# Kernel optimization log

Measured on AMD Instinct MI355X. Metric: run time of the kernel, lower is better.

## Reference

```python
"""Two-layer bidirectional hybrid encoder trunk (parallel gated branches).

Inputs: x (BATCH, SEQ, D_MODEL) float32 plus learned parameters (per-layer tensors stacked on a leading DEPTH axis).
Output: (BATCH, SEQ, D_MODEL).

16 learned meta tokens are prepended (positions 0..15). Each layer: RMSNorm -> one combined input projection whose
columns feed three parallel token mixers plus their SiLU gate paths plus the per-branch sigmoid merge gates:
  A) Hyena order-2 gated two-sided long convolution (implicit filters, FFT convolution, width-3 short convs)
  B) FNet Fourier mixing: real part of the 2-D DFT over (positions, group channels), 4 channel groups
  C) 2-D neighbourhood attention on the 64-wide token grid (min(8,ROWS) x 16 window, 2-D relative bias)
     plus the 16 meta tokens as always-visible keys
Each branch output * SiLU(gate) -> projection to D_MODEL -> * sigmoid(merge gate) -> sum -> output projection -> residual.
A final RMSNorm is applied and the meta tokens are dropped.
"""
import math
import numpy as np
import jax
import jax.numpy as jnp
from jax import lax

D_MODEL = 2048
BATCH = 1
SEQ = 16384
DEPTH = 2

N_META = 16
GRID_W = 64
C_HY = 1024
HY_ORDER = 2
HY_EMB = 33
HY_HID = 64
SHORT_K = 3
C_FN = 1024
FN_GROUPS = 4
C_NA = 1024
NA_HEADS = 16
NA_HEAD_DIM = C_NA // NA_HEADS
NA_KH_MAX = 8
NA_KW = 16
NA_QB = 16
NA_KU = 32
N_BRANCH = 3
EPS = 1e-6
NEG_INF = -1e30
SPLIT_SIZES = ((HY_ORDER + 1) * C_HY, C_HY, C_FN, C_FN, 3 * C_NA, C_NA, N_BRANCH * D_MODEL)
N_IN = sum(SPLIT_SIZES)


def rmsnorm(x, g):
    xf = x.astype(jnp.float32)
    y = xf * lax.rsqrt(jnp.mean(xf * xf, axis=-1, keepdims=True) + EPS)
    return (y * g.astype(jnp.float32)).astype(x.dtype)


def short_conv(x, w, b):
    L = x.shape[1]
    p = SHORT_K // 2
    xp = jnp.pad(x, ((0, 0), (p, p), (0, 0)))
    y = xp[:, 0:L] * w[0]
    for j in range(1, SHORT_K):
        y = y + xp[:, j:j + L] * w[j]
    return y + b


def hyena_filters(L, w1, b1, w2, b2, w3, b3, w4, freq, decay):
    f32 = jnp.float32
    t = jnp.linspace(0.0, 1.0, L, dtype=f32)[:, None]
    bands = (HY_EMB - 1) // 2
    w = 2.0 * math.pi * jnp.arange(L, dtype=f32)[:, None] / L
    f = jnp.linspace(1e-4, bands - 1, bands, dtype=f32)[None, :]
    z = jnp.concatenate([t, jnp.cos(f * w), -jnp.sin(f * w)], axis=-1)
    fr = freq.astype(f32)
    h = jnp.sin(fr * (z @ w1.astype(f32) + b1.astype(f32)))
    h = jnp.sin(fr * (h @ w2.astype(f32) + b2.astype(f32)))
    h = jnp.sin(fr * (h @ w3.astype(f32) + b3.astype(f32)))
    h = (h @ w4.astype(f32)).reshape(L, HY_ORDER, 2, C_HY)
    h = h * jnp.exp(-t[:, :, None, None] * jnp.abs(decay.astype(f32)))
    hf = h[:, :, 0]
    hb = h[:, :, 1]
    k = jnp.concatenate([hf, jnp.zeros((1, HY_ORDER, C_HY), f32), hb[1:][::-1]], axis=0)
    return jnp.fft.rfft(k, axis=0)


def fftconv(v, kf, skip):
    L = v.shape[1]
    vf = jnp.fft.rfft(v.astype(jnp.float32), n=2 * L, axis=1)
    y = jnp.fft.irfft(vf * kf[None], n=2 * L, axis=1)[:, :L]
    return y + v.astype(jnp.float32) * skip.astype(jnp.float32)


def hyena_mixer(u, x1, x2, kf, skip):
    z = fftconv(u, kf[:, 0], skip[0])
    z = x1.astype(jnp.float32) * z
    z = fftconv(z, kf[:, 1], skip[1])
    z = x2.astype(jnp.float32) * z
    return z.astype(u.dtype)


def fourier_mixer(xb):
    B, L, C = xb.shape
    xg = xb.astype(jnp.float32).reshape(B, L, FN_GROUPS, C // FN_GROUPS)
    y = jnp.fft.fft2(xg, axes=(1, 3), norm='ortho').real
    return y.reshape(B, L, C).astype(xb.dtype)


def na_tables(rows):
    kh = min(NA_KH_MAX, rows)
    rs = np.clip(np.arange(rows) - kh // 2, 0, rows - kh)
    cs = np.clip(np.arange(GRID_W) - NA_KW // 2, 0, GRID_W - NA_KW)
    ncb = GRID_W // NA_QB
    cu = np.clip(np.arange(ncb) * NA_QB - NA_KW // 2, 0, GRID_W - NA_KU)
    col_idx = cu[:, None] + np.arange(NA_KU)[None, :]
    qcol = np.arange(ncb)[:, None] * NA_QB + np.arange(NA_QB)[None, :]
    kcol = col_idx[:, None, :]
    qcs = cs[qcol][:, :, None]
    mask = (kcol >= qcs) & (kcol < qcs + NA_KW)
    dc_idx = np.clip(kcol - qcol[:, :, None] + NA_KW - 1, 0, 2 * NA_KW - 2)
    return kh, rs, col_idx, mask, dc_idx


def neighborhood_attention(q, k, v, rpb, meta_bias):
    B, Lt, _ = q.shape
    n = Lt - N_META
    rows = n // GRID_W
    kh, rs, col_idx, mask, dc_idx = na_tables(rows)
    H, dh = NA_HEADS, NA_HEAD_DIM
    scale = dh ** -0.5
    f32 = jnp.float32

    def heads(t):
        return t.reshape(B, Lt, H, dh).transpose(0, 2, 1, 3)

    qh, kh_, vh = heads(q), heads(k), heads(v)
    q_m, k_m, v_m = qh[:, :, :N_META], kh_[:, :, :N_META], vh[:, :, :N_META]

    def grid(t):
        return t[:, :, N_META:].reshape(B, H, rows, GRID_W, dh)

    q_g, k_g, v_g = grid(qh), grid(kh_), grid(vh)
    mb = meta_bias.astype(f32)
    rpb32 = rpb.astype(f32)

    s_m = jnp.einsum('bhqd,bhmd->bhqm', q_m, k_m).astype(f32) * scale + mb[None, :, None, :]
    o_m = jnp.einsum('bhqm,bhmd->bhqd', jax.nn.softmax(s_m, axis=-1).astype(v.dtype), v_m)

    ncb = GRID_W // NA_QB

    def row(args):
        q_r, r, r0 = args
        kb = lax.dynamic_slice_in_dim(k_g, r0, kh, axis=2)[:, :, :, col_idx]
        vb = lax.dynamic_slice_in_dim(v_g, r0, kh, axis=2)[:, :, :, col_idx]
        qb = q_r.reshape(B, H, ncb, NA_QB, dh)
        s_g = jnp.einsum('bhnqd,bhrnkd->bhnqrk', qb, kb).astype(f32) * scale
        dr = r0 + jnp.arange(kh, dtype=jnp.int32) - r + (NA_KH_MAX - 1)
        bias = jnp.take(rpb32, dr, axis=1)[:, :, dc_idx]
        s_g = s_g + bias.transpose(0, 2, 3, 1, 4)[None]
        s_g = jnp.where(mask[:, :, None, :], s_g, NEG_INF)
        s_x = jnp.einsum('bhnqd,bhmd->bhnqm', qb, k_m).astype(f32) * scale + mb[None, :, None, None, :]
        s = jnp.concatenate([s_g.reshape(B, H, ncb, NA_QB, kh * NA_KU), s_x], axis=-1)
        p = jax.nn.softmax(s, axis=-1).astype(v.dtype)
        p_g = p[..., :kh * NA_KU].reshape(B, H, ncb, NA_QB, kh, NA_KU)
        p_x = p[..., kh * NA_KU:]
        o = jnp.einsum('bhnqrk,bhrnkd->bhnqd', p_g, vb) + jnp.einsum('bhnqm,bhmd->bhnqd', p_x, v_m)
        return o.reshape(B, H, GRID_W, dh)

    o_rows = lax.map(row, (jnp.moveaxis(q_g, 2, 0), jnp.arange(rows, dtype=jnp.int32),
                           jnp.asarray(rs, dtype=jnp.int32)))
    o_g = jnp.moveaxis(o_rows, 0, 2).reshape(B, H, n, dh)
    o = jnp.concatenate([o_m, o_g], axis=2)
    return o.transpose(0, 2, 1, 3).reshape(B, Lt, C_NA)


def mixer_layer(h, norm_g, w_in, conv_w, conv_b, w1, b1, w2, b2, w3, b3, w4, freq, decay, skip,
                rpb, meta_bias, w_a, w_b, w_c, w_out):
    L = h.shape[1]
    xn = rmsnorm(h, norm_g)
    z = xn @ w_in
    idx = [int(i) for i in np.cumsum(SPLIT_SIZES)[:-1]]
    hy_in, hy_gate, fn_in, fn_gate, qkv, na_gate, merge = jnp.split(z, idx, axis=-1)
    hy_in = short_conv(hy_in, conv_w, conv_b)
    u, x1, x2 = jnp.split(hy_in, HY_ORDER + 1, axis=-1)
    kf = hyena_filters(L, w1, b1, w2, b2, w3, b3, w4, freq, decay)
    y_a = hyena_mixer(u, x1, x2, kf, skip) * jax.nn.silu(hy_gate)
    y_b = fourier_mixer(fn_in) * jax.nn.silu(fn_gate)
    q, k, v = jnp.split(qkv, 3, axis=-1)
    y_c = neighborhood_attention(q, k, v, rpb, meta_bias) * jax.nn.silu(na_gate)
    g_a, g_b, g_c = jnp.split(jax.nn.sigmoid(merge), N_BRANCH, axis=-1)
    m = g_a * (y_a @ w_a) + g_b * (y_b @ w_b) + g_c * (y_c @ w_c)
    return h + m @ w_out


def setup_inputs(seed: int = 0) -> dict:
    key = jax.random.key(seed)
    ks = jax.random.split(key, 24)

    def nrm(k, shape, std):
        return std * jax.random.normal(k, shape, jnp.float32)

    L = SEQ + N_META
    decay0 = jnp.linspace(math.log(1e-2) / 1.5, math.log(1e-2) / 0.3, C_HY, dtype=jnp.float32)
    return {
        'x': nrm(ks[0], (BATCH, SEQ, D_MODEL), 1.0),
        'meta_tokens': nrm(ks[1], (N_META, D_MODEL), 1.0),
        'norm_g': 1.0 + nrm(ks[2], (DEPTH, D_MODEL), 0.02),
        'w_in': nrm(ks[3], (DEPTH, D_MODEL, N_IN), D_MODEL ** -0.5),
        'hy_conv_w': nrm(ks[4], (DEPTH, SHORT_K, (HY_ORDER + 1) * C_HY), SHORT_K ** -0.5),
        'hy_conv_b': nrm(ks[5], (DEPTH, (HY_ORDER + 1) * C_HY), 0.02),
        'hy_flt_w1': nrm(ks[6], (DEPTH, HY_EMB, HY_HID), HY_EMB ** -0.5),
        'hy_flt_b1': nrm(ks[7], (DEPTH, HY_HID), 0.1),
        'hy_flt_w2': nrm(ks[8], (DEPTH, HY_HID, HY_HID), HY_HID ** -0.5),
        'hy_flt_b2': nrm(ks[9], (DEPTH, HY_HID), 0.1),
        'hy_flt_w3': nrm(ks[10], (DEPTH, HY_HID, HY_HID), HY_HID ** -0.5),
        'hy_flt_b3': nrm(ks[11], (DEPTH, HY_HID), 0.1),
        'hy_flt_w4': nrm(ks[12], (DEPTH, HY_HID, HY_ORDER * 2 * C_HY), 0.5 * L ** -0.5),
        'hy_flt_freq': 1.0 + nrm(ks[13], (DEPTH, HY_HID), 0.1),
        'hy_decay': jnp.broadcast_to(decay0, (DEPTH, HY_ORDER, 2, C_HY)) + nrm(ks[14], (DEPTH, HY_ORDER, 2, C_HY), 0.1),
        'hy_skip': nrm(ks[15], (DEPTH, HY_ORDER, C_HY), 0.5),
        'na_rpb': nrm(ks[16], (DEPTH, NA_HEADS, 2 * NA_KH_MAX - 1, 2 * NA_KW - 1), 0.1),
        'na_meta_bias': nrm(ks[17], (DEPTH, NA_HEADS, N_META), 0.1),
        'w_branch_a': nrm(ks[18], (DEPTH, C_HY, D_MODEL), C_HY ** -0.5),
        'w_branch_b': nrm(ks[19], (DEPTH, C_FN, D_MODEL), C_FN ** -0.5),
        'w_branch_c': nrm(ks[20], (DEPTH, C_NA, D_MODEL), C_NA ** -0.5),
        'w_out': nrm(ks[21], (DEPTH, D_MODEL, D_MODEL), D_MODEL ** -0.5),
        'final_g': 1.0 + nrm(ks[22], (D_MODEL,), 0.02),
    }


def reference(x, meta_tokens, norm_g, w_in, hy_conv_w, hy_conv_b, hy_flt_w1, hy_flt_b1, hy_flt_w2,
              hy_flt_b2, hy_flt_w3, hy_flt_b3, hy_flt_w4, hy_flt_freq, hy_decay, hy_skip, na_rpb,
              na_meta_bias, w_branch_a, w_branch_b, w_branch_c, w_out, final_g):
    B = x.shape[0]
    meta = jnp.broadcast_to(meta_tokens[None].astype(x.dtype), (B, N_META, D_MODEL))
    h = jnp.concatenate([meta, x], axis=1)
    for i in range(DEPTH):
        h = mixer_layer(h, norm_g[i], w_in[i], hy_conv_w[i], hy_conv_b[i],
                        hy_flt_w1[i], hy_flt_b1[i], hy_flt_w2[i], hy_flt_b2[i], hy_flt_w3[i], hy_flt_b3[i],
                        hy_flt_w4[i], hy_flt_freq[i], hy_decay[i], hy_skip[i],
                        na_rpb[i], na_meta_bias[i], w_branch_a[i], w_branch_b[i], w_branch_c[i], w_out[i])
    return rmsnorm(h, final_g)[:, N_META:]
```

## Files before the change

### kernel.hip

```cpp
#include <hip/hip_runtime.h>
#include <hip/hip_cooperative_groups.h>
#include <cstdio>
namespace cg = cooperative_groups;

#define LAS __attribute__((address_space(3)))
typedef unsigned short bf16_t;
typedef short bf16x8 __attribute__((ext_vector_type(8)));
typedef float f32x4 __attribute__((ext_vector_type(4)));
typedef unsigned u32x4 __attribute__((ext_vector_type(4)));
typedef unsigned u32x2 __attribute__((ext_vector_type(2)));

constexpr int L_TOK = 16400, LP = 16640, DM = 2048, NIN = 16384, NMETA = 16, NMAIN = 16384;
constexpr int FN1 = 164, FN2 = 100, FN1P = 192, PROWS = FN2 * FN1P;
constexpr int NTHREADS = 512, LDS_BYTES = 155648;

constexpr size_t SZ_H = (size_t)LP * DM * 4, SZ_XN = (size_t)LP * DM * 2, SZ_XNP = (size_t)PROWS * DM * 2;
constexpr size_t OFF_H = 0;
constexpr size_t OFF_XN = OFF_H + SZ_H;
constexpr size_t OFF_XNP = OFF_XN + SZ_XN;
constexpr size_t OFF_A1 = OFF_XN;
constexpr size_t SZ_A1 = (size_t)FN1 * 1024 * 2 * 128 * 2;
constexpr size_t OFF_HYOUT = OFF_A1 + SZ_A1;
constexpr size_t SZ_HYOUT = (size_t)1024 * LP * 2;
static_assert(OFF_HYOUT + SZ_HYOUT <= OFF_XNP + SZ_XNP, "alias overflow");
constexpr size_t OFF_WT = OFF_XNP + SZ_XNP;
constexpr size_t OFF_WEFF = OFF_WT + (size_t)NIN * DM * 2;
constexpr size_t OFF_WA = OFF_WEFF + (size_t)2048 * 2048 * 2;
constexpr size_t SZ_WBR = (size_t)2048 * 1024 * 2;
constexpr size_t OFF_WO = OFF_WA + 3 * SZ_WBR;
constexpr size_t OFF_HYIN = OFF_WO + (size_t)2048 * 2048 * 2;
constexpr size_t OFF_GATE = OFF_HYIN + (size_t)3072 * LP * 2;
constexpr size_t SZ_GATE = (size_t)LP * 1024 * 2;
constexpr size_t OFF_QKV = OFF_GATE + 3 * SZ_GATE;
constexpr size_t OFF_MERGE = OFF_QKV + (size_t)LP * 3072 * 2;
constexpr size_t OFF_ZT = OFF_MERGE + (size_t)LP * 6144 * 2;
constexpr size_t SZ_ZT = (size_t)2048 * PROWS * 2;
constexpr size_t OFF_M = OFF_ZT;
static_assert(SZ_XN <= SZ_ZT, "alias overflow");
constexpr size_t OFF_FA = OFF_ZT + SZ_ZT;
constexpr size_t OFF_FB = OFF_FA + (size_t)512 * 384 * 2;
constexpr size_t OFF_H3 = OFF_FB + (size_t)FN1 * 256 * 256 * 2;
constexpr size_t WS_END = OFF_H3 + (size_t)2 * L_TOK * 64 * 4;
constexpr size_t HS_HEO = 0, HS_Z2 = 131328, HS_G2 = HS_Z2 + 65792, HSW_STRIDE = HS_G2 + 65792;
constexpr size_t FILT_BYTES = (size_t)L_TOK * 2, HSD_STRIDE = 393728;
constexpr size_t WS_END2 = WS_END + 256 * HSW_STRIDE;
static_assert(HSD_STRIDE >= 12 * FILT_BYTES && HSD_STRIDE * 256 <= (size_t)NMAIN * DM * 4, "scratch overflow");

struct Params {
    const float* x; const float* meta; const float* norm_g; const float* w_in; const float* conv_w; const float* conv_b;
    const float* f_w1; const float* f_b1; const float* f_w2; const float* f_b2; const float* f_w3; const float* f_b3; const float* f_w4;
    const float* f_freq; const float* decay; const float* skip; const float* rpb; const float* meta_bias;
    const float* w_a; const float* w_b; const float* w_c; const float* w_out; const float* final_g;
    float* out; unsigned char* ws;
};

__device__ __forceinline__ int opaque_tid() { int t = threadIdx.x; asm volatile("" : "+v"(t)); return t; }
__device__ __forceinline__ float bf2f(bf16_t b) { return __uint_as_float(((unsigned)b) << 16); }
__device__ __forceinline__ bf16_t f2bf(float f) { unsigned u = __float_as_uint(f); u += 0x7FFFu + ((u >> 16) & 1u); return (bf16_t)(u >> 16); }
__device__ __forceinline__ unsigned cvt_pk_bf16(float lo, float hi) { unsigned r; asm volatile("v_cvt_pk_bf16_f32 %0, %1, %2" : "=v"(r) : "v"(lo), "v"(hi)); return r; }
__device__ __forceinline__ float lo_bf(unsigned u) { return __uint_as_float(u << 16); }
__device__ __forceinline__ float hi_bf(unsigned u) { return __uint_as_float(u & 0xffff0000u); }
__device__ __forceinline__ float silu_f(float v) { return v * __builtin_amdgcn_rcpf(1.0f + __expf(-v)); }
__device__ __forceinline__ float sigm_f(float v) { return __builtin_amdgcn_rcpf(1.0f + __expf(-v)); }
__device__ __forceinline__ float wave_sum(float v) {
#pragma unroll
    for (int o = 32; o >= 1; o >>= 1) v += __shfl_xor(v, o);
    return v;
}

namespace pg8 {
constexpr int BM = 256, BK = 64, HALF = 128, HTB = HALF * BK * 2, STAGE_BYTES = 8 * HTB;
__device__ __forceinline__ int lds_byte(int r, int c) { const int st = (r >> 4) * 2 + (c >> 5), rr = r & 15, cc = c & 31, ob = rr * 64 + cc * 2; return st * 1024 + (ob ^ (((ob >> 9) & 1) << 5)); }
__device__ __forceinline__ void stage_rc(int b, int& R, int& C) { const int st = b / 1024, sb = b % 1024, swz = sb ^ (((sb >> 9) & 1) << 5); R = (st >> 1) * 16 + swz / 64; C = (st & 1) * 32 + (swz % 64) / 2; }
__device__ __forceinline__ int perm32(int rho) { const int n = rho >> 4, i = rho & 15; return 8 * (i >> 2) + 4 * n + (i & 3); }

struct Unit { int pm, pn, aux; size_t offA, offB; };
struct Gemm { const char* base; int lda, ldb, nt, ksplit; long jumpA, jumpB; };

__device__ __forceinline__ void tile_map(int wgid, int nM, int nN, int& pm, int& pn) {
    const int nwg = nM * nN;
    { const int q = nwg / 8, r = nwg % 8, xcd = wgid % 8, off = wgid / 8; wgid = (xcd < r ? xcd * (q + 1) : r * (q + 1) + (xcd - r) * q) + off; }
    const int nig = 8 * nN, gid = wgid / nig, fm = gid * 8, gsz = (nM - fm) < 8 ? (nM - fm) : 8;
    pm = fm + ((wgid % nig) % gsz); pn = (wgid % nig) / gsz;
}

template <class Epi, class Sched>
__device__ __forceinline__ void gemm_phase(LAS unsigned char* lds, const Gemm g, const Sched& S, const Epi& E) {
    const int tid = opaque_tid(), wid = __builtin_amdgcn_readfirstlane(tid >> 6), lane = tid & 63, wr = wid >> 2, wc = wid & 3, fr = lane & 15, fq = lane >> 4;
    const int nt = g.nt;
    unsigned voffA[2], voffB[2];
#pragma unroll
    for (int i = 0; i < 2; ++i) { int R, C; stage_rc(tid * 16 + i * 8192, R, C); const int Rb = (R & ~31) + perm32(R & 31);
        voffA[i] = (unsigned)(R * g.lda + C) * 2u; voffB[i] = (unsigned)(Rb * g.ldb + C) * 2u; }
    const size_t kstep = (size_t)(BK * 2);
    const size_t hstepA = (size_t)HALF * g.lda * 2, hstepB = (size_t)HALF * g.ldb * 2;
    const unsigned ldsw = (unsigned)wid * 1024u;
    const int aoff = lds_byte(wr * 64 + fr, fq * 8), boff = lds_byte(wc * 32 + fr, fq * 8);
#define PG8_KA(p, t) ((p) + (size_t)(t) * kstep + ((t) >= g.ksplit ? g.jumpA : 0l))
#define PG8_KB(p, t) ((p) + (size_t)(t) * kstep + ((t) >= g.ksplit ? g.jumpB : 0l))
#define PG8_SA(b, h) (((b) * 2 + (h)) * HTB)
#define PG8_SB(b, h) ((4 + (b) * 2 + (h)) * HTB)
#define PG8_STAGE(bufoff, gbase, voff) do { _Pragma("unroll") for (int _i = 0; _i < 2; ++_i) \
        __builtin_amdgcn_global_load_lds((const unsigned*)((const char*)(gbase) + (voff)[_i]), (LAS unsigned*)(lds + (bufoff) + ldsw + _i * 8192), 16, 0, 0); } while (0)
#define PG8_LDA(dst, b, h) do { _Pragma("unroll") for (int m = 0; m < 4; ++m) _Pragma("unroll") for (int k = 0; k < 2; ++k) dst[m][k] = *(const LAS bf16x8*)(lds + PG8_SA(b, h) + aoff + m * 2048 + k * 1024); } while (0)
#define PG8_LDB(dst, b, h) do { _Pragma("unroll") for (int n = 0; n < 2; ++n) _Pragma("unroll") for (int k = 0; k < 2; ++k) dst[n][k] = *(const LAS bf16x8*)(lds + PG8_SB(b, h) + boff + n * 2048 + k * 1024); } while (0)
#define PG8_MMA(ai, bj, At, Bt) do { __builtin_amdgcn_s_setprio(1); _Pragma("unroll") for (int m = 0; m < 4; ++m) _Pragma("unroll") for (int n = 0; n < 2; ++n) _Pragma("unroll") for (int k = 0; k < 2; ++k) \
        acc[ai][bj][m][n] = __builtin_amdgcn_mfma_f32_16x16x32_bf16(Bt[n][k], At[m][k], acc[ai][bj][m][n], 0, 0, 0); __builtin_amdgcn_s_setprio(0); } while (0)
#define PG8_WAIT_V(n) asm volatile("s_waitcnt vmcnt(" #n ")" ::: "memory")
#define PG8_WAIT_L(n) asm volatile("s_waitcnt lgkmcnt(" #n ")" ::: "memory")
#define PG8_BAR __builtin_amdgcn_s_barrier()
#define PG8_SCHED __builtin_amdgcn_sched_barrier(0)
    Unit cur, nxt; int ui = 0;
    if (!S.next(0, cur)) return;
    f32x4 acc[2][2][4][2];
#pragma unroll
    for (int a = 0; a < 2; ++a)
#pragma unroll
        for (int b = 0; b < 2; ++b)
#pragma unroll
            for (int m = 0; m < 4; ++m)
#pragma unroll
                for (int n = 0; n < 2; ++n) acc[a][b][m][n] = (f32x4){0.f, 0.f, 0.f, 0.f};
    bf16x8 At[4][2], B0[2][2], B1[2][2];
    const char* cA = g.base + cur.offA; const char* cB = g.base + cur.offB;
    PG8_STAGE(PG8_SB(0, 0), cB, voffB); PG8_STAGE(PG8_SA(0, 0), cA, voffA); PG8_STAGE(PG8_SB(0, 1), cB + hstepB, voffB); PG8_STAGE(PG8_SA(0, 1), cA + hstepA, voffA);
    if (wr == 1) PG8_BAR;
    PG8_WAIT_V(4); PG8_BAR;
    PG8_STAGE(PG8_SB(1, 0), PG8_KB(cB, 1), voffB); PG8_STAGE(PG8_SA(1, 0), PG8_KA(cA, 1), voffA); PG8_STAGE(PG8_SB(1, 1), PG8_KB(cB, 1) + hstepB, voffB);
    PG8_WAIT_V(6); PG8_BAR;
    for (;;) {
        const bool has_next = S.next(ui + 1, nxt);
        const char* nA = has_next ? g.base + nxt.offA : cA; const char* nB = has_next ? g.base + nxt.offB : cB;
        for (int t = 0; t < nt; t += 2) {
            const bool last = (t == nt - 2);
            const char* a1 = PG8_KA(cA, t + 1);
            const char* a2 = last ? nA : PG8_KA(cA, t + 2); const char* b2 = last ? nB : PG8_KB(cB, t + 2);
            const char* a3 = last ? PG8_KA(nA, 1) : PG8_KA(cA, t + 3); const char* b3 = last ? PG8_KB(nB, 1) : PG8_KB(cB, t + 3);
            PG8_LDB(B0, 0, 0); PG8_SCHED; PG8_LDA(At, 0, 0); PG8_STAGE(PG8_SA(1, 1), a1 + hstepA, voffA);
            PG8_WAIT_L(8); PG8_BAR; PG8_WAIT_L(0); PG8_MMA(0, 0, At, B0); PG8_BAR; PG8_SCHED;
            PG8_LDB(B1, 0, 1); PG8_STAGE(PG8_SB(0, 0), b2, voffB);
            PG8_BAR; PG8_WAIT_L(0); PG8_MMA(0, 1, At, B1); PG8_BAR;
            PG8_LDA(At, 0, 1); PG8_STAGE(PG8_SA(0, 0), a2, voffA);
            PG8_BAR; PG8_WAIT_L(0); PG8_MMA(1, 0, At, B0); PG8_BAR; PG8_SCHED;
            PG8_STAGE(PG8_SB(0, 1), b2 + hstepB, voffB);
            PG8_WAIT_V(6); PG8_BAR; PG8_MMA(1, 1, At, B1); PG8_BAR;
            PG8_LDB(B0, 1, 0); PG8_SCHED; PG8_LDA(At, 1, 0); PG8_STAGE(PG8_SA(0, 1), a2 + hstepA, voffA);
            PG8_WAIT_L(8); PG8_BAR; PG8_WAIT_L(0); PG8_MMA(0, 0, At, B0); PG8_BAR; PG8_SCHED;
            PG8_LDB(B1, 1, 1); PG8_STAGE(PG8_SB(1, 0), b3, voffB);
            PG8_BAR; PG8_WAIT_L(0); PG8_MMA(0, 1, At, B1); PG8_BAR;
            PG8_LDA(At, 1, 1); PG8_STAGE(PG8_SA(1, 0), a3, voffA);
            PG8_BAR; PG8_WAIT_L(0); PG8_MMA(1, 0, At, B0); PG8_BAR; PG8_SCHED;
            PG8_STAGE(PG8_SB(1, 1), b3 + hstepB, voffB);
            PG8_WAIT_V(6); PG8_BAR; PG8_MMA(1, 1, At, B1); PG8_BAR;
        }
        E(acc, cur, wr, wc, fr, fq);
        if (!has_next) break;
#pragma unroll
        for (int a = 0; a < 2; ++a)
#pragma unroll
            for (int b = 0; b < 2; ++b)
#pragma unroll
                for (int m = 0; m < 4; ++m)
#pragma unroll
                    for (int n = 0; n < 2; ++n) acc[a][b][m][n] = (f32x4){0.f, 0.f, 0.f, 0.f};
        cur = nxt; cA = nA; cB = nB; ++ui;
    }
    PG8_WAIT_V(0);
    if (wr == 0) PG8_BAR;
    PG8_BAR;
#undef PG8_KA
#undef PG8_KB
#undef PG8_SA
#undef PG8_SB
#undef PG8_STAGE
#undef PG8_LDA
#undef PG8_LDB
#undef PG8_MMA
#undef PG8_WAIT_V
#undef PG8_WAIT_L
#undef PG8_BAR
#undef PG8_SCHED
}
}
using pg8::Unit; using pg8::Gemm;
#define ACC_T const f32x4 (&acc)[2][2][4][2]

enum { K_TOK = 0, K_HYIN = 1, K_F0 = 2, K_FNA = 3, K_FNB = 4, K_BR = 5, K_OUT = 6, K_IN = 7 };
struct SchedAny {
    int kind, G, c;
    __device__ __forceinline__ bool next(int i, Unit& u) const {
        const long Lx = (long)i * G + c;
        switch (kind) {
        case K_IN: {
            if (Lx < 3120) { int pn; pg8::tile_map((int)Lx, 65, 48, u.pm, pn); u.pn = pn < 4 ? 12 + pn : 16 + pn; u.aux = K_TOK;
                u.offA = OFF_XN + (size_t)u.pm * 256 * DM * 2; u.offB = OFF_WT + (size_t)u.pn * 256 * DM * 2; return true; }
            if (Lx < 3900) { pg8::tile_map((int)Lx - 3120, 12, 65, u.pm, u.pn); u.aux = K_HYIN;
                u.offA = OFF_WT + (size_t)u.pm * 256 * DM * 2; u.offB = OFF_XN + (size_t)u.pn * 256 * DM * 2; return true; }
            if (Lx < 4200) { pg8::tile_map((int)Lx - 3900, 4, 75, u.pm, u.pn); u.aux = K_F0;
// ... 592 lines not shown
    const int tid = opaque_tid(); float2* cf = (float2*)smem; float* cff = (float*)smem; float* side = (float*)(smem + 139264);
    const int bid = blockIdx.x;
    __syncthreads();
    bf16_t* w4b = (bf16_t*)(side + SD_W4B);
    for (int i = tid; i < 16 * 64; i += NTHREADS) { const int row = i >> 6, k = i & 63; w4b[i] = f2bf(p.f_w4[((size_t)layer * 64 + k) * 4096 + (row & 3) * 1024 + bid + 256 * (row >> 2)]); }
    __syncthreads();
    const bf16_t* __restrict__ h3b = (const bf16_t*)(p.ws + OFF_H3) + (size_t)layer * L_TOK * 64;
    const int lane = tid & 63, wv = tid >> 6, col = lane & 15, quad = lane >> 4;
    const int chq = bid + 256 * quad;
    float dk[4];
#pragma unroll
    for (int f = 0; f < 4; ++f) dk[f] = fabsf(p.decay[((layer * 2 + (f >> 1)) * 2 + (f & 1)) * 1024 + chq]) * (1.4426950408889634f / (float)(L_TOK - 1));
    const bf16x8 b0 = *(const bf16x8*)(w4b + col * 64 + quad * 8), b1 = *(const bf16x8*)(w4b + col * 64 + 32 + quad * 8);
    bf16_t* __restrict__ g2 = (bf16_t*)(scrW + HS_G2);
    bf16_t* __restrict__ fq = (bf16_t*)(scrD) + (size_t)(quad > 0 ? quad - 1 : 0) * 4 * L_TOK;
#define FG_LOAD(A0, A1, GB) do { _Pragma("unroll") for (int i = 0; i < 8; ++i) { const bf16_t* hr = h3b + (size_t)(((GB) + 8 * i) * 16 + col) * 64 + quad * 8; A0[i] = *(const bf16x8*)hr; A1[i] = *(const bf16x8*)(hr + 32); } } while (0)
#define FG_GROUP(X0, X1, G_) do { f32x4 acc = (f32x4){0.f, 0.f, 0.f, 0.f}; \
        acc = __builtin_amdgcn_mfma_f32_16x16x32_bf16(b0, X0, acc, 0, 0, 0); acc = __builtin_amdgcn_mfma_f32_16x16x32_bf16(b1, X1, acc, 0, 0, 0); \
        const int lag = (G_) * 16 + col; const float fl = -(float)lag; \
        const float v0 = acc[0] * __builtin_amdgcn_exp2f(fl * dk[0]), v1 = acc[1] * __builtin_amdgcn_exp2f(fl * dk[1]), v2 = acc[2] * __builtin_amdgcn_exp2f(fl * dk[2]), v3 = acc[3] * __builtin_amdgcn_exp2f(fl * dk[3]); \
        if (quad == 0) { g2[lag] = f2bf(v2); g2[L_TOK + lag] = f2bf(v3); \
            if (lag < NMAIN) { CFF(lag) = v0; if (lag >= 1) CFF(32768 - lag) = v1; } else { side[SD_GFX + lag - NMAIN] = v0; side[SD_GBX + lag - NMAIN] = v1; } } \
        else { fq[lag] = f2bf(v0); fq[L_TOK + lag] = f2bf(v1); fq[2 * L_TOK + lag] = f2bf(v2); fq[3 * L_TOK + lag] = f2bf(v3); } } while (0)
#define FG_PROC(A0, A1, GB) do { _Pragma("unroll") for (int i = 0; i < 8; ++i) FG_GROUP(A0[i], A1[i], (GB) + 8 * i); } while (0)
    { bf16x8 pa0[8], pa1[8], pb0[8], pb1[8];
      FG_LOAD(pa0, pa1, wv);
#pragma unroll 1
      for (int m = 0; m < 16; m += 2) { const int gbA = wv + 64 * m, gbB = gbA + 64;
          FG_LOAD(pb0, pb1, gbB);
          FG_PROC(pa0, pa1, gbA);
          if (m + 2 < 16) FG_LOAD(pa0, pa1, gbB + 64);
          FG_PROC(pb0, pb1, gbB); }
      if (wv == 0) { const bf16_t* hr = h3b + (size_t)(1024 * 16 + col) * 64 + quad * 8; const bf16x8 x0 = *(const bf16x8*)hr, x1 = *(const bf16x8*)(hr + 32); FG_GROUP(x0, x1, 1024); } }
#undef FG_LOAD
#undef FG_GROUP
#undef FG_PROC
    if (tid == 0) CFF(NMAIN) = 0.f;
    __syncthreads();
}

__device__ void hyena_unit(const Params& p, int layer, int q, unsigned char* smem, unsigned char* scrD, unsigned char* scratch) {
    const int tid = opaque_tid(); float2* cf = (float2*)smem; float* cff = (float*)smem; float* side = (float*)(smem + 139264);
    const int ch = blockIdx.x + 256 * q;
    const bf16_t* hyin = (const bf16_t*)(p.ws + OFF_HYIN);
    HyCh hc; hc.ru = hyin + (size_t)ch * LP; hc.r1 = hyin + (size_t)(1024 + ch) * LP; hc.r2 = hyin + (size_t)(2048 + ch) * LP;
    { const float* cw = p.conv_w + (size_t)layer * 3 * 3072; const float* cb = p.conv_b + (size_t)layer * 3072;
#pragma unroll
      for (int jj = 0; jj < 3; ++jj) { hc.wu[jj] = cw[jj * 3072 + ch]; hc.w1[jj] = cw[jj * 3072 + 1024 + ch]; hc.w2[jj] = cw[jj * 3072 + 2048 + ch]; }
      hc.wu[3] = cb[ch]; hc.w1[3] = cb[1024 + ch]; hc.w2[3] = cb[2048 + ch]; }
    const float sk0 = p.skip[(layer * 2 + 0) * 1024 + ch], sk1 = p.skip[(layer * 2 + 1) * 1024 + ch];
    float* __restrict__ z2g = (float*)(scratch + HS_Z2);
    const bf16_t* filt = q == 0 ? (const bf16_t*)(scratch + HS_G2) - 2 * (size_t)L_TOK : (const bf16_t*)scrD + (size_t)(q - 1) * 4 * L_TOK;
    bf16_t* __restrict__ hyout = (bf16_t*)(p.ws + OFF_HYOUT) + (size_t)ch * LP;
    if (q > 0) { __syncthreads(); filt_to_lds(filt, filt + L_TOK, cf, side); }
    hy_conv<0>(hc, cf, side, scratch);
    {   u32x4 ru_[4], r1_[4]; float ul[4], uh[4], xl[4], xh[4];
#pragma unroll
        for (int i = 0; i < 4; ++i) { const int c = tid + NTHREADS * i; hy_load8(hc.ru, 8 * c, ru_[i], ul[i], uh[i]); hy_load8(hc.r1, 8 * c, r1_[i], xl[i], xh[i]); }
#pragma unroll
        for (int i = 0; i < 5; ++i) { const int c = i < 4 ? tid + NTHREADS * i : NCHUNK - 2 + tid;
            if (i < 4 || tid < 2) { float u8[8], x8[8];
                if (i < 4) { hy_calc8(ru_[i], ul[i], uh[i], hc.wu, u8); hy_calc8(r1_[i], xl[i], xh[i], hc.w1, x8); } else { hy_val8(hc.ru, 8 * c, hc.wu, u8); hy_val8(hc.r1, 8 * c, hc.w1, x8); }
                const float2* s = cf + PADI(4 * c); const float2 y0 = s[0], y1 = s[1], y2 = s[2], y3 = s[3];
                const f32x4 o0 = (f32x4){x8[0] * (y0.x + sk0 * u8[0]), x8[1] * (y0.y + sk0 * u8[1]), x8[2] * (y1.x + sk0 * u8[2]), x8[3] * (y1.y + sk0 * u8[3])};
                const f32x4 o1 = (f32x4){x8[4] * (y2.x + sk0 * u8[4]), x8[5] * (y2.y + sk0 * u8[5]), x8[6] * (y3.x + sk0 * u8[6]), x8[7] * (y3.y + sk0 * u8[7])};
                *(f32x4*)(z2g + 8 * c) = o0; *(f32x4*)(z2g + 8 * c + 4) = o1; } } }
    __syncthreads();
    filt_to_lds(filt + 2 * (size_t)L_TOK, filt + 3 * (size_t)L_TOK, cf, side);
    hy_conv<1>(hc, cf, side, scratch);
    {   u32x4 r2_[4]; float xl[4], xh[4]; f32x4 z0[4], z1[4];
#pragma unroll
        for (int i = 0; i < 4; ++i) { const int c = tid + NTHREADS * i; hy_load8(hc.r2, 8 * c, r2_[i], xl[i], xh[i]); z0[i] = *(const f32x4*)(z2g + 8 * c); z1[i] = *(const f32x4*)(z2g + 8 * c + 4); }
#pragma unroll
        for (int i = 0; i < 5; ++i) { const int c = i < 4 ? tid + NTHREADS * i : NCHUNK - 2 + tid;
            if (i < 4 || tid < 2) { float x8[8]; f32x4 p0, p1;
                if (i < 4) { hy_calc8(r2_[i], xl[i], xh[i], hc.w2, x8); p0 = z0[i]; p1 = z1[i]; } else { hy_val8(hc.r2, 8 * c, hc.w2, x8); p0 = *(const f32x4*)(z2g + 8 * c); p1 = *(const f32x4*)(z2g + 8 * c + 4); }
                const float2* s = cf + PADI(4 * c); const float2 y0 = s[0], y1 = s[1], y2 = s[2], y3 = s[3];
                u32x4 w; w.x = cvt_pk_bf16(x8[0] * (y0.x + sk1 * p0[0]), x8[1] * (y0.y + sk1 * p0[1])); w.y = cvt_pk_bf16(x8[2] * (y1.x + sk1 * p0[2]), x8[3] * (y1.y + sk1 * p0[3]));
                w.z = cvt_pk_bf16(x8[4] * (y2.x + sk1 * p1[0]), x8[5] * (y2.y + sk1 * p1[1])); w.w = cvt_pk_bf16(x8[6] * (y3.x + sk1 * p1[2]), x8[7] * (y3.y + sk1 * p1[3]));
                *(u32x4*)(hyout + 8 * c) = w; } } }
    __syncthreads();
}

__device__ void transpose_phase(const Params& p, unsigned char* smem) {
    const int tid = opaque_tid(), G = gridDim.x; bf16_t* tile0 = (bf16_t*)smem;
    const bf16_t* __restrict__ hyout = (const bf16_t*)(p.ws + OFF_HYOUT); bf16_t* ya = (bf16_t*)(p.ws + OFF_GATE);
    const int cl = tid >> 3, t8 = (tid & 7) * 8, tl = tid >> 3, c8 = (tid & 7) * 8;
    u32x4 ph = (u32x4){0u, 0u, 0u, 0u}, pg = ph;
    constexpr int TOT = 16 * 257;
    int u = blockIdx.x;
    __syncthreads();
    if (u < TOT) { const int ct = u & 15, tt = u >> 4; ph = *(const u32x4*)(hyout + (size_t)(ct * 64 + cl) * LP + tt * 64 + t8); const int t = tt * 64 + tl; if (t < L_TOK) pg = *(const u32x4*)(ya + (size_t)t * 1024 + ct * 64 + c8); }
    int buf = 0;
    for (; u < TOT; u += G) { bf16_t* tile = tile0 + buf * (64 * 72); const int ct = u & 15, tt = u >> 4;
        *(u32x4*)(tile + cl * 72 + t8) = ph; const u32x4 g = pg;
        { const int un = u + G; if (un < TOT) { const int ct2 = un & 15, tt2 = un >> 4; ph = *(const u32x4*)(hyout + (size_t)(ct2 * 64 + cl) * LP + tt2 * 64 + t8); const int t2 = tt2 * 64 + tl; if (t2 < L_TOK) pg = *(const u32x4*)(ya + (size_t)t2 * 1024 + ct2 * 64 + c8); } }
        __syncthreads();
        const int t = tt * 64 + tl;
        if (t < L_TOK) { float v[8];
#pragma unroll
            for (int i = 0; i < 8; ++i) v[i] = bf2f(tile[(c8 + i) * 72 + tl]);
            u32x4 w; w.x = cvt_pk_bf16(v[0] * lo_bf(g.x), v[1] * hi_bf(g.x)); w.y = cvt_pk_bf16(v[2] * lo_bf(g.y), v[3] * hi_bf(g.y)); w.z = cvt_pk_bf16(v[4] * lo_bf(g.z), v[5] * hi_bf(g.z)); w.w = cvt_pk_bf16(v[6] * lo_bf(g.w), v[7] * hi_bf(g.w));
            *(u32x4*)(ya + (size_t)t * 1024 + ct * 64 + c8) = w; }
        buf ^= 1; }
    __syncthreads();
}

__device__ void phase_final(const Params& p) {
    const int tid = opaque_tid(), lane = tid & 63, wv = tid >> 6; const float* h = (const float*)(p.ws + OFF_H);
    for (int l = NMETA + blockIdx.x * 8 + wv; l < L_TOK; l += gridDim.x * 8) { const f32x4* row = (const f32x4*)(h + (size_t)l * DM); f32x4 v[8]; float ss = 0.f;
#pragma unroll
        for (int i = 0; i < 8; ++i) { v[i] = row[i * 64 + lane]; ss += v[i][0] * v[i][0] + v[i][1] * v[i][1] + v[i][2] * v[i][2] + v[i][3] * v[i][3]; }
        ss = wave_sum(ss); const float inv = rsqrtf(ss * (1.0f / DM) + 1e-6f); f32x4* o = (f32x4*)(p.out + (size_t)(l - NMETA) * DM);
#pragma unroll
        for (int i = 0; i < 8; ++i) { const f32x4 gg = ((const f32x4*)p.final_g)[i * 64 + lane]; o[i * 64 + lane] = v[i] * inv * gg; } }
}

__device__ void mini_branch(const Params& p) {
    const int tid = opaque_tid(), lane = tid & 63, wv = tid >> 6, nt_ = blockIdx.x * 8 + wv;
    if (nt_ < 128) { const int rc = lane & 15, quad = lane >> 4; const int n0 = nt_ * 16;
        const bf16_t* mg = (const bf16_t*)(p.ws + OFF_MERGE); bf16_t* mb = (bf16_t*)(p.ws + OFF_M);
        float tot[4] = {0.f, 0.f, 0.f, 0.f};
#pragma unroll 1
        for (int br = 0; br < 3; ++br) { const bf16_t* A = (const bf16_t*)(p.ws + OFF_GATE + (size_t)br * SZ_GATE) + (size_t)(NMAIN + rc) * 1024 + quad * 8;
            const bf16_t* B = (const bf16_t*)(p.ws + OFF_WA + (size_t)br * SZ_WBR) + (size_t)(n0 + rc) * 1024 + quad * 8;
            f32x4 acc = (f32x4){0.f, 0.f, 0.f, 0.f};
#pragma unroll 1
            for (int kb = 0; kb < 32; kb += 8) { bf16x8 av[8], bv[8];
#pragma unroll
                for (int i = 0; i < 8; ++i) { av[i] = *(const bf16x8*)(A + (kb + i) * 32); bv[i] = *(const bf16x8*)(B + (kb + i) * 32); }
#pragma unroll
                for (int i = 0; i < 8; ++i) acc = __builtin_amdgcn_mfma_f32_16x16x32_bf16(av[i], bv[i], acc, 0, 0, 0); }
#pragma unroll
            for (int r = 0; r < 4; ++r) tot[r] += acc[r] * bf2f(mg[(size_t)(NMAIN + quad * 4 + r) * 6144 + br * 2048 + n0 + rc]); }
#pragma unroll
        for (int r = 0; r < 4; ++r) mb[(size_t)(NMAIN + quad * 4 + r) * DM + n0 + rc] = f2bf(tot[r]); }
}
__device__ void mini_out(const Params& p, int layer) {
    const int tid = opaque_tid(), lane = tid & 63, wv = tid >> 6, nt_ = blockIdx.x * 8 + wv;
    if (nt_ < 128) { const int rc = lane & 15, quad = lane >> 4; const int n0 = nt_ * 16;
        const bf16_t* A = (const bf16_t*)(p.ws + OFF_M) + (size_t)(NMAIN + rc) * DM + quad * 8; const bf16_t* B = (const bf16_t*)(p.ws + OFF_WO) + (size_t)(n0 + rc) * DM + quad * 8;
        f32x4 acc = (f32x4){0.f, 0.f, 0.f, 0.f};
#pragma unroll 1
        for (int kb = 0; kb < 64; kb += 8) { bf16x8 av[8], bv[8];
#pragma unroll
            for (int i = 0; i < 8; ++i) { av[i] = *(const bf16x8*)(A + (kb + i) * 32); bv[i] = *(const bf16x8*)(B + (kb + i) * 32); }
#pragma unroll
            for (int i = 0; i < 8; ++i) acc = __builtin_amdgcn_mfma_f32_16x16x32_bf16(av[i], bv[i], acc, 0, 0, 0); }
        float* h = (float*)(p.ws + OFF_H);
#pragma unroll
        for (int r = 0; r < 4; ++r) { const size_t row = NMAIN + quad * 4 + r; const float bs = layer == 0 ? p.x[(row - NMETA) * DM + n0 + rc] : h[row * DM + n0 + rc]; h[row * DM + n0 + rc] = bs + acc[r]; } }
}

enum { OP_P1 = 0, OP_SYNC, OP_GEMM, OP_NA, OP_HYENA, OP_TRANS, OP_NOP };
__global__ void __launch_bounds__(512, 2) hybrid_fwd(Params p) {
    extern __shared__ __attribute__((aligned(16))) unsigned char smem[];
    cg::grid_group grid = cg::this_grid();
    LAS unsigned char* lds = (LAS unsigned char*)smem;
    const int bid = blockIdx.x, G = gridDim.x;
    phase_prep0(p, smem);
    constexpr int NOPS = 17;
#pragma clang loop unroll(disable)
    for (int step = 0; step < 2 * NOPS; ++step) {
        const int layer = step / NOPS, s = step - layer * NOPS;
        int op, kind = 0;
        switch (s) {
        case 0: op = OP_P1; break;
        case 2: op = OP_GEMM; kind = K_IN; break;
        case 3: case 4: op = OP_NOP; break;
        case 6: op = OP_GEMM; kind = K_FNA; break;
        case 7: op = OP_NA; break;
        case 8: op = OP_HYENA; break;
        case 10: op = OP_GEMM; kind = K_FNB; break;
        case 11: op = OP_TRANS; break;
        case 13: op = OP_GEMM; kind = K_BR; break;
        case 15: op = OP_GEMM; kind = K_OUT; break;
        default: op = OP_SYNC; break;
        }
        if (op == OP_NOP) { }
        else if (op == OP_SYNC) { grid.sync(); }
        else if (op == OP_GEMM) {
            Gemm g; g.base = (const char*)p.ws; g.jumpA = 0; g.jumpB = 0;
            switch (kind) {
            case K_FNA: g.lda = 384; g.ldb = FN1P; g.nt = 6; g.ksplit = 3; g.jumpB = (long)((size_t)1024 * PROWS * 2) - 384l; break;
            case K_FNB: g.lda = 256; g.ldb = 256; g.nt = 4; g.ksplit = 4; break;
            case K_BR:  g.lda = 1024; g.ldb = 1024; g.nt = 16; g.ksplit = 16; break;
            default:    g.lda = DM; g.ldb = DM; g.nt = 32; g.ksplit = 32; break;
            }
            SchedAny S{kind, G, bid}; EpiAny E{kind, p.ws, layer, p.x, p.meta};
            pg8::gemm_phase(lds, g, S, E);
            if (kind == K_BR) mini_branch(p); else if (kind == K_OUT) mini_out(p, layer);
        }
        else if (op == OP_P1) { phase_p1(p, layer, smem); }
        else if (op == OP_NA) { na_phase(p, layer, smem); if (bid == G - 1) na_meta_unit(p, layer); }
        else if (op == OP_HYENA) { unsigned char* scrD = (unsigned char*)p.out + (size_t)bid * HSD_STRIDE; unsigned char* scrW = p.ws + WS_END + (size_t)bid * HSW_STRIDE;
            hyena_filters(p, layer, smem, scrD, scrW);
#pragma clang loop unroll(disable)
            for (int q = 0; q < 4; ++q) hyena_unit(p, layer, q, smem, scrD, scrW); }
        else { transpose_phase(p, smem); }
    }
    phase_final(p);
}

extern "C" void kernel_launch(void* const* d_in, const int* in_sizes, int n_in, void* d_out, int out_size, void* d_ws, size_t ws_size, hipStream_t stream) {
    static int grid_blocks = 0;
    if (grid_blocks == 0) {
        if (n_in != 23 || ws_size < WS_END2) { fprintf(stderr, "kernel_launch: need 23 inputs and %zu bytes of workspace (got %d, %zu)\n", (size_t)WS_END2, n_in, ws_size); grid_blocks = -1; return; }
        int dev = 0, cus = 0, per_cu = 0;
        hipGetDevice(&dev); hipDeviceGetAttribute(&cus, hipDeviceAttributeMultiprocessorCount, dev);
        if (hipFuncSetAttribute((const void*)hybrid_fwd, hipFuncAttributeMaxDynamicSharedMemorySize, LDS_BYTES) != hipSuccess) { fprintf(stderr, "kernel_launch: hipFuncSetAttribute failed\n"); grid_blocks = -1; return; }
        hipOccupancyMaxActiveBlocksPerMultiprocessor(&per_cu, (const void*)hybrid_fwd, NTHREADS, LDS_BYTES);
        if (per_cu < 1) per_cu = 1;
        grid_blocks = cus * per_cu;
        if (grid_blocks > 256) grid_blocks = 256;
        if (grid_blocks != 256) { fprintf(stderr, "kernel_launch: this kernel needs 256 co-resident workgroups (got %d)\n", grid_blocks); grid_blocks = -1; return; }
    }
    if (grid_blocks < 0) return;
    Params p{};
    const float** f = (const float**)&p;
    for (int i = 0; i < 23; ++i) f[i] = (const float*)d_in[i];
    p.out = (float*)d_out; p.ws = (unsigned char*)d_ws;
    void* args[] = {&p};
    hipError_t e = hipLaunchCooperativeKernel((const void*)hybrid_fwd, dim3(grid_blocks), dim3(NTHREADS), args, LDS_BYTES, stream);
    if (e != hipSuccess) fprintf(stderr, "cooperative launch failed: %s (grid %d)\n", hipGetErrorString(e), grid_blocks);
}
```

Measured before the change: 5.554 ms.

## Replace cooperative grid.sync with hierarchical per-XCD atomic barrier

Swaps the cooperative-groups grid sync for a custom two-level barrier after the first sync. Blocks first arrive on a counter for their own XCD, then one leader per XCD arrives on a top-level counter. Release and acquire fences are agent-scoped. The aim is to cut barrier latency and contention on the single global counter across the many grid syncs. The cost is extra complexity, spin-wait timeouts that could silently break the barrier, and a global counter-zeroing step whose ordering relative to the first grid.sync is delicate.

```diff
diff --git a/kernel.hip b/kernel.hip
--- a/kernel.hip
+++ b/kernel.hip
@@ -12,7 +12,7 @@
 
 constexpr int L_TOK = 16400, LP = 16640, DM = 2048, NIN = 16384, NMETA = 16, NMAIN = 16384;
 constexpr int FN1 = 164, FN2 = 100, FN1P = 192, PROWS = FN2 * FN1P;
-constexpr int NTHREADS = 512, LDS_BYTES = 155648;
+constexpr int NTHREADS = 512, LDS_PHASE_BYTES = 155648, LDS_BYTES = LDS_PHASE_BYTES + 16;
 
 constexpr size_t SZ_H = (size_t)LP * DM * 4, SZ_XN = (size_t)LP * DM * 2, SZ_XNP = (size_t)PROWS * DM * 2;
 constexpr size_t OFF_H = 0;
@@ -43,7 +43,8 @@
 constexpr size_t WS_END = OFF_H3 + (size_t)2 * L_TOK * 64 * 4;
 constexpr size_t HS_HEO = 0, HS_Z2 = 131328, HS_G2 = HS_Z2 + 65792, HSW_STRIDE = HS_G2 + 65792;
 constexpr size_t FILT_BYTES = (size_t)L_TOK * 2, HSD_STRIDE = 393728;
-constexpr size_t WS_END2 = WS_END + 256 * HSW_STRIDE;
+constexpr size_t OFF_BAR = WS_END + 256 * HSW_STRIDE;
+constexpr size_t WS_END2 = OFF_BAR + 16384;
 static_assert(HSD_STRIDE >= 12 * FILT_BYTES && HSD_STRIDE * 256 <= (size_t)NMAIN * DM * 4, "scratch overflow");
 
 struct Params {
@@ -942,12 +943,72 @@
         for (int r = 0; r < 4; ++r) { const size_t row = NMAIN + quad * 4 + r; const float bs = layer == 0 ? p.x[(row - NMETA) * DM + n0 + rc] : h[row * DM + n0 + rc]; h[row * DM + n0 + rc] = bs + acc[r]; } }
 }
 
+#define XB_TMO      128
+#define XB_XCNT(j)  (256  + 64 * (j))
+#define XB_XSUB(j)  (1280 + 64 * (j))
+#define XB_XGEN(j)  (2304 + 64 * (j))
+#define XB_TOP      3328
+#define XB_TOPGEN   3392
+#define XCD_BAR_WORDS 3456
+#define XB_SPIN_CAP (1u << 18)
+__device__ __forceinline__ unsigned xb_ld(unsigned* p)              { return __hip_atomic_load(p, __ATOMIC_RELAXED, __HIP_MEMORY_SCOPE_AGENT); }
+__device__ __forceinline__ unsigned xb_add(unsigned* p, unsigned v) { return __hip_atomic_fetch_add(p, v, __ATOMIC_RELAXED, __HIP_MEMORY_SCOPE_AGENT); }
+__device__ __forceinline__ unsigned xb_xcc_id() { return (unsigned)__builtin_amdgcn_s_getreg((3 << 11) | 20) & 0xFu; }
+#define XB_SPIN(cond, bar) do { unsigned _sp = 0; while (cond) { __builtin_amdgcn_s_sleep(1); \
+    if ((++_sp & 255u) == 0u) { if (xb_ld(&(bar)[XB_TMO])) break; if (_sp > XB_SPIN_CAP) { atomicAdd(&(bar)[XB_TMO], 1u); break; } } } } while (0)
+struct XcdBarrier { unsigned* bar; unsigned x; volatile LAS unsigned* st; };
+__device__ __forceinline__ void xcd_barrier_complete(unsigned* bar, unsigned x, unsigned& nloc, unsigned& nx) {
+    const unsigned G = gridDim.x * gridDim.y * gridDim.z;
+    unsigned sum, cnt, mine, sp = 0u;
+    for (;;) {
+        sum = 0u; cnt = 0u; mine = 0u;
+#pragma unroll
+        for (unsigned j = 0; j < 16; ++j) { const unsigned c = xb_ld(&bar[XB_XCNT(j)]); sum += c; cnt += (c > 0u) ? 1u : 0u; mine = (j == x) ? c : mine; }
+        if (sum == G) break;
+        __builtin_amdgcn_s_sleep(1);
+        if ((++sp & 255u) == 0u) { if (xb_ld(&bar[XB_TMO])) break; if (sp > XB_SPIN_CAP) { atomicAdd(&bar[XB_TMO], 1u); break; } }
+    }
+    nloc = mine > 0u ? mine : 1u; nx = cnt > 0u ? cnt : 1u;
+}
+__device__ __forceinline__ void xcd_barrier(const XcdBarrier& b) {
+    asm volatile("s_waitcnt vmcnt(0)" ::: "memory");
+    __syncthreads();
+    if (threadIdx.x == 0) {
+        unsigned* bar = b.bar;
+        __builtin_amdgcn_s_waitcnt(0);
+        unsigned nloc = b.st[0], nx = b.st[1];
+        if (nloc == 0u) { xcd_barrier_complete(bar, b.x, nloc, nx); b.st[0] = nloc; b.st[1] = nx; }
+        const unsigned old = xb_add(&bar[XB_XSUB(b.x)], 1u);
+        const unsigned gen = old / nloc;
+        if (old + 1u == (gen + 1u) * nloc) {
+            __builtin_amdgcn_fence(__ATOMIC_RELEASE, "agent");
+            asm volatile("s_waitcnt vmcnt(0)" ::: "memory");
+            const unsigned og = xb_add(&bar[XB_TOP], 1u);
+            const unsigned tg = og / nx;
+            if (og + 1u == (tg + 1u) * nx) xb_add(&bar[XB_TOPGEN], 1u);
+            else XB_SPIN(xb_ld(&bar[XB_TOPGEN]) == tg, bar);
+            __builtin_amdgcn_fence(__ATOMIC_ACQUIRE, "agent");
+            xb_add(&bar[XB_XGEN(b.x)], 1u);
+            asm volatile("s_waitcnt vmcnt(0)" ::: "memory");
+        } else {
+            XB_SPIN(xb_ld(&bar[XB_XGEN(b.x)]) == gen, bar);
+            __builtin_amdgcn_fence(__ATOMIC_ACQUIRE, "agent");
+            asm volatile("s_waitcnt vmcnt(0)" ::: "memory");
+        }
+    }
+    __syncthreads();
+}
+
 enum { OP_P1 = 0, OP_SYNC, OP_GEMM, OP_NA, OP_HYENA, OP_TRANS, OP_NOP };
 __global__ void __launch_bounds__(512, 2) hybrid_fwd(Params p) {
     extern __shared__ __attribute__((aligned(16))) unsigned char smem[];
     cg::grid_group grid = cg::this_grid();
     LAS unsigned char* lds = (LAS unsigned char*)smem;
     const int bid = blockIdx.x, G = gridDim.x;
+    XcdBarrier xb; xb.bar = (unsigned*)(p.ws + OFF_BAR); xb.x = xb_xcc_id(); xb.st = (volatile LAS unsigned*)(lds + LDS_PHASE_BYTES);
+    if (bid == 0) for (int i = opaque_tid(); i < XCD_BAR_WORDS; i += NTHREADS) xb.bar[i] = 0u;
+    if (opaque_tid() == 0) { xb.st[0] = 0u; xb.st[1] = 0u; }
+    __syncthreads();
     phase_prep0(p, smem);
     constexpr int NOPS = 17;
 #pragma clang loop unroll(disable)
@@ -968,7 +1029,7 @@
         default: op = OP_SYNC; break;
         }
         if (op == OP_NOP) { }
-        else if (op == OP_SYNC) { grid.sync(); }
+        else if (op == OP_SYNC) { if (step == 1) { grid.sync(); if (opaque_tid() == 0) (void)xb_add(&xb.bar[XB_XCNT(xb.x)], 1u); } else xcd_barrier(xb); }
         else if (op == OP_GEMM) {
             Gemm g; g.base = (const char*)p.ws; g.jumpA = 0; g.jumpB = 0;
             switch (kind) {
```

After: 5.356 ms. 3.6% less time.
